# Optimization experiments

Measured on AMD Instinct MI355X. Metric: run time of the kernel, lower is better.

Reference implementation:

```python
import math
import jax, jax.numpy as jnp
from jax import lax
import numpy as np

D_MODEL = 1024
BATCH = 4
SEQ = 4096
DEPTH = 2
DEC_BATCH = 32
DEC_SEQ = 8
PAST_LEN = 16384

A_HEADS = 8
A_HEAD_DIM = 64
A_WIDTH = A_HEADS * A_HEAD_DIM
DILATED_PATTERNS = ((128, 1), (512, 4), (2048, 16))
WIN_MAX = max(w for w, _ in DILATED_PATTERNS)
B_HEADS = 4
B_KEY_DIM = 128
B_VAL_DIM = 128
B_KEY_WIDTH = B_HEADS * B_KEY_DIM
B_VAL_WIDTH = B_HEADS * B_VAL_DIM
HGRN_CHUNK = 64
D_FF = 2816
NORM_EPS = 1e-6
IN_SPLIT_SIZES = (A_WIDTH, A_WIDTH, A_WIDTH, B_KEY_WIDTH, B_KEY_WIDTH, B_VAL_WIDTH, B_VAL_WIDTH)
IN_WIDTH = sum(IN_SPLIT_SIZES)
MIX_WIDTH = A_WIDTH + B_VAL_WIDTH


def rmsnorm(x, g):
    xf = x.astype(jnp.float32)
    y = xf * lax.rsqrt(jnp.mean(xf * xf, axis=-1, keepdims=True) + NORM_EPS)
    return (y * g.astype(jnp.float32)).astype(x.dtype)


def swiglu(x, w_gate, w_up, w_down):
    return (jax.nn.silu(x @ w_gate) * (x @ w_up)) @ w_down


def dilated_window_prompt(q, k, v, window, dilation):
    B, S, H, Dh = q.shape
    steps = window // dilation
    n = S // dilation
    nb = -(-n // steps)
    pad = nb * steps - n

    def to_blocks(t):
        t = t.reshape(B, n, dilation, H, Dh).transpose(0, 2, 1, 3, 4)
        t = jnp.pad(t, ((0, 0), (0, 0), (0, pad), (0, 0), (0, 0)))
        return t.reshape(B, dilation, nb, steps, H, Dh)

    def with_prev(t):
        prev = jnp.pad(t, ((0, 0), (0, 0), (1, 0), (0, 0), (0, 0), (0, 0)))[:, :, :-1]
        return jnp.concatenate([prev, t], axis=3)

    qb = to_blocks(q)
    kw = with_prev(to_blocks(k))
    vw = with_prev(to_blocks(v))
    s = jnp.einsum('brcqhd,brckhd->brchqk', qb, kw).astype(jnp.float32) / math.sqrt(Dh)
    qi = jnp.arange(steps)[:, None]
    ki = jnp.arange(2 * steps)[None, :]
    dist = steps + qi - ki
    band = (dist >= 0) & (dist <= steps)
    exists = (jnp.arange(nb) > 0)[:, None, None] | (ki >= steps)[None]
    mask = band[None] & exists
    s = jnp.where(mask[:, None], s, -jnp.inf)
    lse = jax.nn.logsumexp(s, axis=-1)
    p = jnp.exp(s - lse[..., None])
    o = jnp.einsum('brchqk,brckhd->brcqhd', p, vw.astype(jnp.float32))
    o = o.reshape(B, dilation, nb * steps, H, Dh)[:, :, :n]
    o = o.transpose(0, 2, 1, 3, 4).reshape(B, S, H, Dh)
    lse = lse.transpose(0, 1, 2, 4, 3).reshape(B, dilation, nb * steps, H)[:, :, :n]
    lse = lse.transpose(0, 2, 1, 3).reshape(B, S, H)
    return o, lse


def dilated_window_sample(q, k_all, v_all, window, dilation):
    B, T, H, Dh = q.shape
    N = k_all.shape[1]
    steps = window // dilation
    idx = (N - T + jnp.arange(T))[:, None] - dilation * jnp.arange(steps + 1)[None, :]
    valid = idx >= 0
    idx = jnp.maximum(idx, 0)
    kg = k_all[:, idx]
    vg = v_all[:, idx]
    s = jnp.einsum('bthd,btjhd->bthj', q, kg).astype(jnp.float32) / math.sqrt(Dh)
    s = jnp.where(valid[:, None, :], s, -jnp.inf)
    lse = jax.nn.logsumexp(s, axis=-1)
    p = jnp.exp(s - lse[..., None])
    o = jnp.einsum('bthj,btjhd->bthd', p, vg.astype(jnp.float32))
    return o, lse


def dilated_mixture(outs):
    o = jnp.stack([oi for oi, _ in outs])
    lse = jnp.stack([li for _, li in outs])
    w = jax.nn.softmax(lse, axis=0)
    return jnp.sum(w[..., None] * o, axis=0)


def hgrn2_scan(q, k, v, log_f, s0, chunk):
    B, T, H, K = q.shape
    V = v.shape[-1]
    nc = T // chunk

    def split(t):
        return t.reshape(B, nc, chunk, H, t.shape[-1]).transpose(1, 0, 3, 2, 4)

    causal = jnp.tril(jnp.ones((chunk, chunk), dtype=bool))

    def step(S, xs):
        qc, kc, vc, gc = xs
        G = jnp.cumsum(gc, axis=2)
        o_inter = jnp.einsum('bhck,bhkv->bhcv', qc * jnp.exp(G), S)
        diff = G[:, :, :, None, :] - G[:, :, None, :, :]
        decay = jnp.exp(jnp.where(causal[:, :, None], diff, -jnp.inf))
        A = jnp.einsum('bhtk,bhsk,bhtsk->bhts', qc, kc, decay)
        o = o_inter + jnp.einsum('bhts,bhsv->bhtv', A, vc)
        G_last = G[:, :, -1:, :]
        S_new = jnp.exp(G_last[:, :, 0, :])[..., None] * S + jnp.einsum(
            'bhck,bhcv->bhkv', kc * jnp.exp(G_last - G), vc)
        return S_new, o

    S_fin, o = lax.scan(step, s0, (split(q), split(k), split(v), split(log_f)))
    o = o.transpose(1, 0, 3, 2, 4).reshape(B, T, H, V)
    return o, S_fin


def token_mixing(hn, w_in_l, attn_g_l, lb_l, hgrn_g_l, w_out_l, k_past, v_past, s0):
    B, T, _ = hn.shape
    f32 = jnp.float32
    z = hn @ w_in_l
    split_at = [int(c) for c in np.cumsum(IN_SPLIT_SIZES)[:-1]]
    aq, ak, av, bq, bf, bi, bg = jnp.split(z, split_at, axis=-1)
    aq = aq.reshape(B, T, A_HEADS, A_HEAD_DIM)
    ak = ak.reshape(B, T, A_HEADS, A_HEAD_DIM)
    av = av.reshape(B, T, A_HEADS, A_HEAD_DIM)

    if k_past is None:
        outs = [dilated_window_prompt(aq, ak, av, w, d) for (w, d) in DILATED_PATTERNS]
        keep = min(WIN_MAX, T)
        k_new, v_new = ak[:, T - keep:], av[:, T - keep:]
        s_init = jnp.zeros((B, B_HEADS, B_KEY_DIM, B_VAL_DIM), f32)
    else:
        k_all = jnp.concatenate([k_past.astype(ak.dtype), ak], axis=1)
        v_all = jnp.concatenate([v_past.astype(av.dtype), av], axis=1)
        outs = [dilated_window_sample(aq, k_all, v_all, w, d) for (w, d) in DILATED_PATTERNS]
        k_new, v_new = ak, av
        s_init = s0.astype(f32)
    o_a = rmsnorm(dilated_mixture(outs).reshape(B, T, A_WIDTH), attn_g_l)

    qh = jax.nn.silu(bq.astype(f32)).reshape(B, T, B_HEADS, B_KEY_DIM)
    f = lb_l + (1.0 - lb_l) * jax.nn.sigmoid(bf.astype(f32))
    f = f.reshape(B, T, B_HEADS, B_KEY_DIM)
    log_f = jnp.log(f)
    kh = 1.0 - f
    vh = bi.astype(f32).reshape(B, T, B_HEADS, B_VAL_DIM)
    chunk = HGRN_CHUNK if T % HGRN_CHUNK == 0 else T
    o_b, s_fin = hgrn2_scan(qh, kh, vh, log_f, s_init, chunk)
    o_b = rmsnorm(o_b, hgrn_g_l) * jax.nn.silu(bg.astype(f32).reshape(B, T, B_HEADS, B_VAL_DIM))

    o = jnp.concatenate([o_a, o_b.reshape(B, T, B_VAL_WIDTH)], axis=-1).astype(hn.dtype)
    return o @ w_out_l, k_new, v_new, s_fin


def setup_inputs(seed: int = 0) -> dict:
    key = jax.random.key(seed)
    ks = iter(jax.random.split(key, 32))
    f32 = jnp.float32
    win_buf = min(WIN_MAX, PAST_LEN)

    def w(shape, fan_in):
        return jax.random.normal(next(ks), shape, f32) * fan_in ** -0.5

    def gain(shape):
        return 1.0 + 0.02 * jax.random.normal(next(ks), shape, f32)

    return {
        'x_prompt': jax.random.normal(next(ks), (BATCH, SEQ, D_MODEL), f32),
        'x_sample': jax.random.normal(next(ks), (DEC_BATCH, DEC_SEQ, D_MODEL), f32),
        'cache_attn_k': jax.random.normal(next(ks), (DEPTH, DEC_BATCH, win_buf, A_HEADS, A_HEAD_DIM), f32),
        'cache_attn_v': jax.random.normal(next(ks), (DEPTH, DEC_BATCH, win_buf, A_HEADS, A_HEAD_DIM), f32),
        'state_hgrn': 0.3 * jax.random.normal(next(ks), (DEPTH, DEC_BATCH, B_HEADS, B_KEY_DIM, B_VAL_DIM), f32),
        'ff1_pre_g': gain((DEPTH, D_MODEL)),
        'ff1_w_gate': w((DEPTH, D_MODEL, D_FF), D_MODEL),
        'ff1_w_up': w((DEPTH, D_MODEL, D_FF), D_MODEL),
        'ff1_w_down': w((DEPTH, D_FF, D_MODEL), D_FF),
        'ff1_post_g': gain((DEPTH, D_MODEL)),
        'mix_pre_g': gain((DEPTH, D_MODEL)),
        'w_in': w((DEPTH, D_MODEL, IN_WIDTH), D_MODEL),
        'attn_norm_g': gain((DEPTH, A_WIDTH)),
        'hgrn_lb_logits': 0.5 * jax.random.normal(next(ks), (DEPTH, B_KEY_WIDTH), f32),
        'hgrn_norm_g': gain((DEPTH, B_VAL_DIM)),
        'w_out': w((DEPTH, MIX_WIDTH, D_MODEL), MIX_WIDTH),
        'mix_post_g': gain((DEPTH, D_MODEL)),
        'ff2_pre_g': gain((DEPTH, D_MODEL)),
        'ff2_w_gate': w((DEPTH, D_MODEL, D_FF), D_MODEL),
        'ff2_w_up': w((DEPTH, D_MODEL, D_FF), D_MODEL),
        'ff2_w_down': w((DEPTH, D_FF, D_MODEL), D_FF),
        'ff2_post_g': gain((DEPTH, D_MODEL)),
    }


def reference(x_prompt, x_sample, cache_attn_k, cache_attn_v, state_hgrn,
              ff1_pre_g, ff1_w_gate, ff1_w_up, ff1_w_down, ff1_post_g,
              mix_pre_g, w_in, attn_norm_g, hgrn_lb_logits, hgrn_norm_g, w_out, mix_post_g,
              ff2_pre_g, ff2_w_gate, ff2_w_up, ff2_w_down, ff2_post_g):
    lb_soft = jax.nn.softmax(hgrn_lb_logits.astype(jnp.float32), axis=0)
    lower_bounds = jnp.cumsum(lb_soft, axis=0) - lb_soft[0]

    def layer(x, l, k_past, v_past, s0):
        h = x + 0.5 * rmsnorm(swiglu(rmsnorm(x, ff1_pre_g[l]), ff1_w_gate[l], ff1_w_up[l], ff1_w_down[l]),
                              ff1_post_g[l])
        m, k_new, v_new, s_new = token_mixing(rmsnorm(h, mix_pre_g[l]), w_in[l], attn_norm_g[l],
                                              lower_bounds[l], hgrn_norm_g[l], w_out[l], k_past, v_past, s0)
        h = h + rmsnorm(m, mix_post_g[l])
        h = h + 0.5 * rmsnorm(swiglu(rmsnorm(h, ff2_pre_g[l]), ff2_w_gate[l], ff2_w_up[l], ff2_w_down[l]),
                              ff2_post_g[l])
        return h, k_new, v_new, s_new

    hp, hs = x_prompt, x_sample
    kp_l, vp_l, sp_l, ks_l, vs_l, ss_l = [], [], [], [], [], []
    for l in range(DEPTH):
        hp, kp, vp, sp = layer(hp, l, None, None, None)
        hs, kd, vd, sd = layer(hs, l, cache_attn_k[l], cache_attn_v[l], state_hgrn[l])
        kp_l.append(kp); vp_l.append(vp); sp_l.append(sp)
        ks_l.append(kd); vs_l.append(vd); ss_l.append(sd)
    new_k_prompt = jnp.stack(kp_l)
    new_v_prompt = jnp.stack(vp_l)
    new_state_prompt = jnp.stack(sp_l)
    new_k_sample = jnp.stack(ks_l)
    new_v_sample = jnp.stack(vs_l)
    new_state_sample = jnp.stack(ss_l)
    return (hp, hs, new_k_prompt, new_v_prompt, new_state_prompt, new_k_sample, new_v_sample, new_state_sample)
```

## Files before the change

kernel.hip:

```cpp
#include <hip/hip_runtime.h>
#include <hip/hip_cooperative_groups.h>
#include <cstdio>
#include <cstdint>
namespace cg = cooperative_groups;

#ifndef MK_MULTI
#define MK_MULTI 0
#endif

namespace pg8 {
#define PG8_LAS __attribute__((address_space(3)))
typedef unsigned short bf16_t;
typedef short bf16x8 __attribute__((ext_vector_type(8)));
typedef float f32x4 __attribute__((ext_vector_type(4)));
typedef unsigned u32x4 __attribute__((ext_vector_type(4)));
constexpr int BM = 256, BK = 64, HALF = 128, HTB = HALF * BK * 2  , STAGE_BYTES = 8 * HTB, NXCD = 8, WGM = 8;

__host__ __device__ __forceinline__ int lds_byte(int r, int c) { const int st = (r >> 4) * 2 + (c >> 5), rr = r & 15, cc = c & 31, ob = rr * 64 + cc * 2; return st * 1024 + (ob ^ (((ob >> 9) & 1) << 5)); }
__host__ __device__ __forceinline__ void stage_rc(int b, int& R, int& C) { const int st = b / 1024, sb = b % 1024, swz = sb ^ (((sb >> 9) & 1) << 5); R = (st >> 1) * 16 + swz / 64; C = (st & 1) * 32 + (swz % 64) / 2; }
__host__ __device__ __forceinline__ int perm32(int rho) { const int n = rho >> 4, i = rho & 15; return 8 * (i >> 2) + 4 * n + (i & 3); }

struct Unit { int pm, pn; };
struct Gemm { const bf16_t* A; const bf16_t* Bt; int M, N, K; };

// ... 326 lines not shown
            const float mx = fmaxf(l0, fmaxf(l1, l2));
            float w0 = __expf(l0 - mx), w1 = __expf(l1 - mx), w2 = __expf(l2 - mx);
            const float iw = 1.f / (w0 + w1 + w2); w0 *= iw; w1 *= iw; w2 *= iw;
            const v4u p0 = *((const v4u*)(OP + ((size_t)0 * M + row) * 512) + lane), p1 = *((const v4u*)(OP + ((size_t)1 * M + row) * 512) + lane), p2 = *((const v4u*)(OP + ((size_t)2 * M + row) * 512) + lane);
            a0[0] = w0 * bflo(p0.x) + w1 * bflo(p1.x) + w2 * bflo(p2.x); a0[1] = w0 * bfhi(p0.x) + w1 * bfhi(p1.x) + w2 * bfhi(p2.x);
            a0[2] = w0 * bflo(p0.y) + w1 * bflo(p1.y) + w2 * bflo(p2.y); a0[3] = w0 * bfhi(p0.y) + w1 * bfhi(p1.y) + w2 * bfhi(p2.y);
            a1[0] = w0 * bflo(p0.z) + w1 * bflo(p1.z) + w2 * bflo(p2.z); a1[1] = w0 * bfhi(p0.z) + w1 * bfhi(p1.z) + w2 * bfhi(p2.z);
            a1[2] = w0 * bflo(p0.w) + w1 * bflo(p1.w) + w2 * bflo(p2.w); a1[3] = w0 * bfhi(p0.w) + w1 * bfhi(p1.w) + w2 * bfhi(p2.w);
        }
        float sa = (a0[0] * a0[0] + a0[1] * a0[1]) + (a0[2] * a0[2] + a0[3] * a0[3]) + (a1[0] * a1[0] + a1[1] * a1[1]) + (a1[2] * a1[2] + a1[3] * a1[3]);
        sa = wave_sum(sa);
        const float ra = rsqrtf(sa * (1.f / 512.f) + EPS);
        const f32x4 ag0 = *((const f32x4*)attn_g + 2 * lane), ag1 = *((const f32x4*)attn_g + 2 * lane + 1);
        const f32x4 oa0 = a0 * ag0 * ra, oa1 = a1 * ag1 * ra;
        v4u wa;
        wa.x = pk2(oa0[0], oa0[1]); wa.y = pk2(oa0[2], oa0[3]); wa.z = pk2(oa1[0], oa1[1]); wa.w = pk2(oa1[2], oa1[3]);
        *((v4u*)(O + (size_t)row * D) + lane) = wa;
        if (row >= MP) {
            const f32x4 h0 = *((const f32x4*)(OH + (size_t)row * 512) + 2 * lane), h1 = *((const f32x4*)(OH + (size_t)row * 512) + 2 * lane + 1);
            const f32x4 g0 = *((const f32x4*)(Z + (size_t)row * NIN + SEG_BG) + 2 * lane), g1 = *((const f32x4*)(Z + (size_t)row * NIN + SEG_BG) + 2 * lane + 1);
            float sh = (h0[0] * h0[0] + h0[1] * h0[1]) + (h0[2] * h0[2] + h0[3] * h0[3]) + (h1[0] * h1[0] + h1[1] * h1[1]) + (h1[2] * h1[2] + h1[3] * h1[3]);
#pragma unroll
            for (int o = 1; o < 16; o <<= 1) sh += __shfl_xor(sh, o);
            const float rh = rsqrtf(sh * (1.f / 128.f) + EPS);
            const f32x4 hg0 = *((const f32x4*)hgrn_g + 2 * (lane & 15)), hg1 = *((const f32x4*)hgrn_g + 2 * (lane & 15) + 1);
            const f32x4 ob0 = h0 * hg0 * rh * g0, ob1 = h1 * hg1 * rh * g1;
            v4u wb;
            wb.x = pk2(ob0[0], ob0[1]); wb.y = pk2(ob0[2], ob0[3]); wb.z = pk2(ob1[0], ob1[1]); wb.w = pk2(ob1[2], ob1[3]);
            *((v4u*)(O + (size_t)row * D + 512) + lane) = wb;
        }
    }
}

typedef float f32x2 __attribute__((ext_vector_type(2)));
struct HgIn { f32x4 f, q; float v; };
__device__ __forceinline__ void hg_load(HgIn (&d)[4], const float* Z, int rowbase, int t0, int T, int h, int kq, int vcol) {
#pragma unroll
    for (int i = 0; i < 4; ++i) {
        int t = t0 + i; t = t < T ? t : T - 1;
        const float* zr = Z + (size_t)(rowbase + t) * NIN + h * 128;
        d[i].f = *(const f32x4*)(zr + SEG_BF + kq * 4); d[i].q = *(const f32x4*)(zr + SEG_BQ + kq * 4);
        d[i].v = zr[SEG_BI + vcol];
    }
}
__device__ __forceinline__ void hg_step4(const HgIn (&d)[4], f32x2& Sa, f32x2& Sb, LAS float* scr, int slot0, int lane) {
#pragma unroll
    for (int i = 0; i < 4; ++i) {
        const f32x2 vv = {d[i].v, d[i].v};
        const f32x2 fa = {d[i].f[0], d[i].f[1]}, fb = {d[i].f[2], d[i].f[3]}, qa = {d[i].q[0], d[i].q[1]}, qb = {d[i].q[2], d[i].q[3]};
        Sa = fa * (Sa - vv) + vv; Sb = fb * (Sb - vv) + vv;
        const f32x2 pr = qa * Sa + qb * Sb;
        scr[(slot0 + i) * 64 + lane] = pr[0] + pr[1];
    }
}
template <int BS>
__device__ __forceinline__ void hgrn_task(const float* Z, float* OH, const float* s0, float* sout, int rowbase, int T, int h, int vg, LAS float* scr, int lane) {
    const int kq = lane & 31, g = lane >> 5, vcol = vg * 2 + g;
    f32x2 Sa, Sb;
    Sa[0] = s0 ? s0[(size_t)(kq * 4 + 0) * 128 + vcol] : 0.f; Sa[1] = s0 ? s0[(size_t)(kq * 4 + 1) * 128 + vcol] : 0.f;
    Sb[0] = s0 ? s0[(size_t)(kq * 4 + 2) * 128 + vcol] : 0.f; Sb[1] = s0 ? s0[(size_t)(kq * 4 + 3) * 128 + vcol] : 0.f;
    HgIn A[4], B[4];
    hg_load(A, Z, rowbase, 0, T, h, kq, vcol);
    for (int t0 = 0; t0 < T; t0 += BS) {
#pragma unroll 1
        for (int u = 0; u < BS; u += 8) {
            hg_load(B, Z, rowbase, t0 + u + 4, T, h, kq, vcol);
            hg_step4(A, Sa, Sb, scr, u, lane);
            hg_load(A, Z, rowbase, t0 + u + 8, T, h, kq, vcol);
            hg_step4(B, Sa, Sb, scr, u + 4, lane);
        }
        __builtin_amdgcn_wave_barrier(); LDS_WAIT();
        if (kq < BS) {
            float sum = 0.f;
#pragma unroll 8
            for (int i = 0; i < 32; ++i) sum += scr[kq * 64 + g * 32 + ((i + kq) & 31)];
            OH[(size_t)(rowbase + t0 + kq) * 512 + h * 128 + vcol] = sum;
        }
        __builtin_amdgcn_wave_barrier(); LDS_WAIT();
    }
    sout[(size_t)(kq * 4 + 0) * 128 + vcol] = Sa[0]; sout[(size_t)(kq * 4 + 1) * 128 + vcol] = Sa[1];
    sout[(size_t)(kq * 4 + 2) * 128 + vcol] = Sb[0]; sout[(size_t)(kq * 4 + 3) * 128 + vcol] = Sb[1];
}

typedef short bf16x8 __attribute__((ext_vector_type(8)));
typedef float f32x16 __attribute__((ext_vector_type(16)));
typedef float f32x2_t __attribute__((ext_vector_type(2))); typedef __bf16 bf16x2_t __attribute__((ext_vector_type(2)));
__device__ __forceinline__ unsigned cvtpk(float lo, float hi) { f32x2_t v = {lo, hi}; bf16x2_t b = __builtin_convertvector(v, bf16x2_t); return __builtin_bit_cast(unsigned, b); }
#define MFMA32(a, b, c) __builtin_amdgcn_mfma_f32_32x32x16_bf16((a), (b), (c), 0, 0, 0)
__device__ __forceinline__ void attn_unit(int u, const bf16* QB, const bf16* KB, const bf16* VB, bf16* OP, float* LSE, LAS unsigned char* vimg, int lane) {
    const int h = u & 7; int t = u >> 3; const int tile = t & 127; t >>= 7; const int p = t % 3, b = t / 3;
    const int sh = 2 * p, r = tile >> (7 - sh), qt = tile & ((128 >> sh) - 1);
    const int c = lane & 31, hi = lane >> 5;
    const int qrow = b * SEQ + ((32 * qt + c) << sh) + r;
    bf16x8 qf[4];
#pragma unroll
    for (int ks = 0; ks < 4; ++ks) qf[ks] = *(const bf16x8*)(QB + (size_t)qrow * 512 + h * 64 + ks * 16 + hi * 8);
    f32x16 o0, o1;
#pragma unroll
    for (int i = 0; i < 16; ++i) { o0[i] = 0.f; o1[i] = 0.f; }
    float m = -INFINITY, l = 0.f;
    const int pr = (c & 0x13) | ((c & 8) >> 1) | ((c & 4) << 1);
    const int kt0 = (qt >= 4) ? 0 : 4 - qt;
    const int kb0 = 32 * qt - 128;
    const bf16* kbase = KB + h * 64 + hi * 8; const bf16* vbase = VB + h * 64 + hi * 8;
    bf16x8 kf[2][4], vf[2][4];
#define ATT_LOAD(KT, BUF) do { const int kb_ = kb0 + 32 * (KT); const size_t kr_ = (size_t)(b * SEQ + ((kb_ + pr) << sh) + r) * 512, vr_ = (size_t)(b * SEQ + ((kb_ + c) << sh) + r) * 512; \
        _Pragma("unroll") for (int ks = 0; ks < 4; ++ks) kf[BUF][ks] = *(const bf16x8*)(kbase + kr_ + ks * 16); \
        _Pragma("unroll") for (int ks = 0; ks < 4; ++ks) vf[BUF][ks] = *(const bf16x8*)(vbase + vr_ + ks * 16); } while (0)
#pragma unroll
    for (int kt = 0; kt < 5; ++kt) {
        if (kt == kt0) ATT_LOAD(kt, kt & 1);
        if (kt >= kt0) {
            if (kt < 4) ATT_LOAD(kt + 1, (kt + 1) & 1);
            f32x16 s;
#pragma unroll
            for (int i = 0; i < 16; ++i) s[i] = 0.f;
#pragma unroll
            for (int ks = 0; ks < 4; ++ks) s = MFMA32(kf[kt & 1][ks], qf[ks], s);
#pragma unroll
            for (int ks = 0; ks < 4; ++ks)
#pragma unroll
                for (int e = 0; e < 8; ++e) *(LAS short*)(vimg + (ks * 16 + hi * 8 + e) * 80 + c * 2) = vf[kt & 1][ks][e];
            if (kt == 0) {
#pragma unroll
                for (int i = 0; i < 16; ++i) { const int ko = 16 * (i >> 3) + 8 * hi + (i & 7); s[i] = (ko >= c) ? s[i] : -INFINITY; }
            } else if (kt == 4) {
#pragma unroll
                for (int i = 0; i < 16; ++i) { const int ko = 16 * (i >> 3) + 8 * hi + (i & 7); s[i] = (ko <= c) ? s[i] : -INFINITY; }
            }
            float tmax = s[0];
#pragma unroll
            for (int i = 1; i < 16; ++i) tmax = fmaxf(tmax, s[i]);
            tmax = fmaxf(tmax, __shfl_xor(tmax, 32));
            const float mn = fmaxf(m, tmax), alpha = __expf(m - mn);
            float ls = 0.f;
#pragma unroll
            for (int i = 0; i < 16; ++i) { s[i] = __expf(s[i] - mn); ls += s[i]; }
            ls += __shfl_xor(ls, 32);
            l = l * alpha + ls; m = mn;
#pragma unroll
            for (int i = 0; i < 16; ++i) { o0[i] *= alpha; o1[i] *= alpha; }
            bf16x8 pf[2];
#pragma unroll
            for (int s2 = 0; s2 < 2; ++s2) { v4u w; w.x = cvtpk(s[8 * s2 + 0], s[8 * s2 + 1]); w.y = cvtpk(s[8 * s2 + 2], s[8 * s2 + 3]); w.z = cvtpk(s[8 * s2 + 4], s[8 * s2 + 5]); w.w = cvtpk(s[8 * s2 + 6], s[8 * s2 + 7]);
                pf[s2] = __builtin_bit_cast(bf16x8, w); }
            __builtin_amdgcn_wave_barrier(); LDS_WAIT();
#pragma unroll
            for (int s2 = 0; s2 < 2; ++s2) {
                const bf16x8 a0 = *(const LAS bf16x8*)(vimg + c * 80 + (16 * s2 + 8 * hi) * 2);
                const bf16x8 a1 = *(const LAS bf16x8*)(vimg + (32 + c) * 80 + (16 * s2 + 8 * hi) * 2);
                o0 = MFMA32(a0, pf[s2], o0); o1 = MFMA32(a1, pf[s2], o1);
            }
            __builtin_amdgcn_wave_barrier(); LDS_WAIT();
        }
    }
#undef ATT_LOAD
    const float inv = 1.f / l;
    bf16* orow = OP + ((size_t)p * M + qrow) * 512 + h * 64;
#pragma unroll
    for (int gq = 0; gq < 4; ++gq) {
        unsigned long long w0 = (unsigned long long)cvtpk(o0[4 * gq] * inv, o0[4 * gq + 1] * inv) | ((unsigned long long)cvtpk(o0[4 * gq + 2] * inv, o0[4 * gq + 3] * inv) << 32);
        unsigned long long w1 = (unsigned long long)cvtpk(o1[4 * gq] * inv, o1[4 * gq + 1] * inv) | ((unsigned long long)cvtpk(o1[4 * gq + 2] * inv, o1[4 * gq + 3] * inv) << 32);
        *(unsigned long long*)(orow + 8 * gq + 4 * hi) = w0;
        *(unsigned long long*)(orow + 32 + 8 * gq + 4 * hi) = w1;
    }
    if (hi == 0) LSE[((size_t)p * M + qrow) * 8 + h] = m + __logf(l);
}

__device__ __forceinline__ const float* skv_ptr(int b, int idx, int h, int seg, const float* Z, const float* cache, int l) {
    if (idx >= 2048) return Z + (size_t)(MP + b * 8 + (idx - 2048)) * NIN + seg + h * 64;
    return cache + ((((size_t)l * 32 + b) * 2048 + idx) * 8 + h) * 64;
}
__device__ __forceinline__ v4u aent(float c, const float* p) { v4u e; e.x = __builtin_bit_cast(unsigned, c); e.y = 0u; const unsigned long long a = (unsigned long long)p; e.z = (unsigned)a; e.w = (unsigned)(a >> 32); return e; }
__device__ __forceinline__ float dot64(const f32x4 (&q)[16], const float* kp) {
    float a0 = 0.f, a1 = 0.f, a2 = 0.f, a3 = 0.f;
#pragma unroll
    for (int i = 0; i < 16; ++i) { const f32x4 k = *((const f32x4*)kp + i); a0 = fmaf(q[i][0], k[0], a0); a1 = fmaf(q[i][1], k[1], a1); a2 = fmaf(q[i][2], k[2], a2); a3 = fmaf(q[i][3], k[3], a3); }
    return (a0 + a1) + (a2 + a3);
}
__device__ __forceinline__ void attn_sample_item(int it, int l, const float* Z, const float* ck, const float* cv, bf16* OP, float* LSE, LAS v4u* scr, int lane) {
    const int p = it % 3, h = (it / 3) & 7, rs = it / 24, b = rs >> 3, pos = 2048 + (rs & 7), row = MP + rs, d = 1 << (2 * p);
    float s0, sa, sb;
    const int ia = pos - d * (1 + lane), ib = pos - d * (65 + lane);
    {
        const float* qp = Z + (size_t)row * NIN + SEG_Q + h * 64;
        f32x4 q[16];
#pragma unroll
        for (int i = 0; i < 16; ++i) q[i] = *((const f32x4*)qp + i);
        s0 = dot64(q, skv_ptr(b, pos, h, SEG_K, Z, ck, l));
        sa = dot64(q, skv_ptr(b, ia, h, SEG_K, Z, ck, l));
        sb = dot64(q, skv_ptr(b, ib, h, SEG_K, Z, ck, l));
    }
    const float m = fmaxf(s0, wave_max(fmaxf(sa, sb)));
    const float e0 = __expf(s0 - m), ea = __expf(sa - m), eb = __expf(sb - m);
    const float lsum = e0 + wave_sum(ea + eb), inv = 1.f / lsum;
    const float* vself = skv_ptr(b, pos, h, SEG_V, Z, cv, l);
    scr[1 + lane] = aent(ea * inv, skv_ptr(b, ia, h, SEG_V, Z, cv, l));
    scr[65 + lane] = aent(eb * inv, skv_ptr(b, ib, h, SEG_V, Z, cv, l));
    if (lane < 4) scr[lane == 0 ? 0 : 128 + lane] = aent(lane == 0 ? e0 * inv : 0.f, vself);
    __builtin_amdgcn_wave_barrier(); LDS_WAIT();
    const int ks = lane >> 4, c4 = (lane & 15) * 4;
    f32x4 acc = {0.f, 0.f, 0.f, 0.f};
#pragma unroll 11
    for (int i = 0; i < 33; ++i) { const v4u e = scr[4 * i + ks]; const float* vp = (const float*)(((unsigned long long)e.w << 32) | e.z);
        const f32x4 v = *(const f32x4*)(vp + c4); acc = acc + v * __builtin_bit_cast(float, e.x); }
#pragma unroll
    for (int i = 0; i < 4; ++i) { acc[i] += __shfl_xor(acc[i], 16); acc[i] += __shfl_xor(acc[i], 32); }
    if (lane < 16) *(unsigned long long*)(OP + ((size_t)p * M + row) * 512 + h * 64 + c4) = (unsigned long long)cvtpk(acc[0], acc[1]) | ((unsigned long long)cvtpk(acc[2], acc[3]) << 32);
    if (lane == 0) LSE[((size_t)p * M + row) * 8 + h] = m + __logf(lsum);
    __builtin_amdgcn_wave_barrier(); LDS_WAIT();
}

__device__ __forceinline__ void hg_pass_a(int unit, const float* Z, float* U, float* DEC, LAS unsigned char* img, int lane) {
    const int kh = unit & 1, vh = (unit >> 1) & 1, cg = unit >> 2, c = cg & 63, seq = cg >> 6, h = seq & 3, b = seq >> 2;
    const size_t rowbase = (size_t)b * SEQ + c * 64;
    const float* zf = Z + rowbase * NIN + SEG_BF + h * 128 + kh * 64 + lane;
    const float* zv = Z + rowbase * NIN + SEG_BI + h * 128 + vh * 64 + lane;
    LAS unsigned char* imk = img; LAS unsigned char* imv = img + 9216;
    {
        float fv[64]; float tot = 0.f;
#pragma unroll
        for (int t = 0; t < 64; ++t) { fv[t] = zf[(size_t)t * NIN]; }
#pragma unroll
        for (int t = 0; t < 64; ++t) tot += __logf(fv[t]);
        float g = 0.f;
#pragma unroll
        for (int t8 = 0; t8 < 8; ++t8) {
            float kk[8];
#pragma unroll
            for (int j = 0; j < 8; ++j) { const float f = fv[t8 * 8 + j]; g += __logf(f); kk[j] = (1.f - f) * __expf(tot - g); }
            v4u w; w.x = cvtpk(kk[0], kk[1]); w.y = cvtpk(kk[2], kk[3]); w.z = cvtpk(kk[4], kk[5]); w.w = cvtpk(kk[6], kk[7]);
            *(LAS v4u*)(imk + lane * 144 + t8 * 16) = w;
        }
        if (vh == 0) DEC[(size_t)cg * 128 + kh * 64 + lane] = __expf(tot);
    }
    {
#pragma unroll
        for (int t8 = 0; t8 < 8; ++t8) {
            float vv[8];
#pragma unroll
            for (int j = 0; j < 8; ++j) vv[j] = zv[(size_t)(t8 * 8 + j) * NIN];
            v4u w; w.x = cvtpk(vv[0], vv[1]); w.y = cvtpk(vv[2], vv[3]); w.z = cvtpk(vv[4], vv[5]); w.w = cvtpk(vv[6], vv[7]);
            *(LAS v4u*)(imv + lane * 144 + t8 * 16) = w;
        }
    }
    __builtin_amdgcn_wave_barrier(); LDS_WAIT();
    const int cc = lane & 31, hi = lane >> 5;
#pragma unroll
    for (int vt = 0; vt < 2; ++vt)
#pragma unroll
        for (int kt = 0; kt < 2; ++kt) {
            f32x16 acc;
#pragma unroll
            for (int i = 0; i < 16; ++i) acc[i] = 0.f;
#pragma unroll
            for (int ts = 0; ts < 4; ++ts) {
                const bf16x8 a = *(const LAS bf16x8*)(imv + (vt * 32 + cc) * 144 + (16 * ts + 8 * hi) * 2);
                const bf16x8 bb = *(const LAS bf16x8*)(imk + (kt * 32 + cc) * 144 + (16 * ts + 8 * hi) * 2);
                acc = MFMA32(a, bb, acc);
            }
            float* up = U + ((size_t)cg * 128 + vh * 64 + vt * 32) * 128 + kh * 64 + kt * 32 + cc;
#pragma unroll
            for (int i = 0; i < 16; ++i) up[(size_t)((i & 3) + 8 * (i >> 2) + 4 * hi) * 128] = acc[i];
        }
    __builtin_amdgcn_wave_barrier(); LDS_WAIT();
}
__device__ __forceinline__ void hg_pass_b(const float* __restrict__ U, const float* __restrict__ DEC, bf16* __restrict__ SPREV, float* __restrict__ sfin, int gtid, int nthr) {
    for (int e = gtid * 2; e < 16 * 16384; e += nthr * 2) {
        const int seq = e >> 14, v = (e >> 7) & 127, k = e & 127;
        f32x2 S = {0.f, 0.f};
        const size_t eo = (size_t)v * 128 + k;
#pragma unroll 8
        for (int c = 0; c < 64; ++c) {
            const size_t cg = (size_t)seq * 64 + c;
            const f32x2 u = *(const f32x2*)(U + cg * 16384 + eo), dd = *(const f32x2*)(DEC + cg * 128 + k);
            *(unsigned*)(SPREV + cg * 16384 + eo) = cvtpk(S[0], S[1]);
            S = dd * S + u;
        }
        sfin[(size_t)seq * 16384 + (size_t)k * 128 + v] = S[0];
        sfin[(size_t)seq * 16384 + (size_t)(k + 1) * 128 + v] = S[1];
    }
}
constexpr int PC_QT = 0, PC_Q1 = 17408, PC_K0 = 26112, PC_K1 = 34816, PC_VT = 52224, PC_AM = 70656, PC_PRE = 79872, PC_RED = 81920;
__device__ __forceinline__ float exp_c(float x) { return __expf(fminf(x, 80.f)); }
__device__ __forceinline__ void hg_pass_c(int cg, const float* Z, const bf16* SPREV, const float* hgrn_g, bf16* O, LAS unsigned char* lds, int tid) {
    const int c = cg & 63, seq = cg >> 6, h = seq & 3, b = seq >> 2;
    const size_t rowbase = (size_t)b * SEQ + c * 64;
    const int kd = tid & 127, tq = tid >> 7, lane = tid & 63, wave = tid >> 6, cc = lane & 31, hi = lane >> 5;
    LAS float* PRE = (LAS float*)(lds + PC_PRE); LAS float* RED = (LAS float*)(lds + PC_RED);
    {
        const float* zr = Z + (rowbase + tq * 16) * NIN + h * 128 + kd;
        float fv[16], cs[16]; float run = 0.f;
#pragma unroll
        for (int j = 0; j < 16; ++j) fv[j] = zr[(size_t)j * NIN + SEG_BF];
#pragma unroll
        for (int j = 0; j < 16; ++j) { run += __logf(fv[j]); cs[j] = run; }
        PRE[tq * 128 + kd] = run;
        {
            float vv[16];
#pragma unroll
            for (int j = 0; j < 16; ++j) vv[j] = zr[(size_t)j * NIN + SEG_BI];
            v4u w0, w1; w0.x = cvtpk(vv[0], vv[1]); w0.y = cvtpk(vv[2], vv[3]); w0.z = cvtpk(vv[4], vv[5]); w0.w = cvtpk(vv[6], vv[7]);
            w1.x = cvtpk(vv[8], vv[9]); w1.y = cvtpk(vv[10], vv[11]); w1.z = cvtpk(vv[12], vv[13]); w1.w = cvtpk(vv[14], vv[15]);
            *(LAS v4u*)(lds + PC_VT + kd * 144 + tq * 32) = w0; *(LAS v4u*)(lds + PC_VT + kd * 144 + tq * 32 + 16) = w1;
        }
        __syncthreads();
        const float p0 = PRE[kd], p1 = PRE[128 + kd], p2 = PRE[256 + kd];
        const float pre = (tq > 0 ? p0 : 0.f) + (tq > 1 ? p1 : 0.f) + (tq > 2 ? p2 : 0.f);
        const float g31 = p0 + p1;
#pragma unroll
        for (int j = 0; j < 16; ++j) {
            const int t = tq * 16 + j;
            const float g = pre + cs[j], q = zr[(size_t)j * NIN + SEG_BQ], kk = 1.f - fv[j];
            *(LAS unsigned short*)(lds + PC_QT + t * 272 + kd * 2) = (unsigned short)cvtpk(q * __expf(g), 0.f);
            *(LAS unsigned short*)(lds + PC_K1 + t * 272 + kd * 2) = (unsigned short)cvtpk(kk * exp_c(g31 - g), 0.f);
            if (tq >= 2) *(LAS unsigned short*)(lds + PC_Q1 + (t - 32) * 272 + kd * 2) = (unsigned short)cvtpk(q * __expf(g - g31), 0.f);
            else         *(LAS unsigned short*)(lds + PC_K0 + t * 272 + kd * 2) = (unsigned short)cvtpk(kk * exp_c(-g), 0.f);
        }
    }
    __syncthreads();
    if (wave < 3) {
        const int st = (wave == 2) ? 1 : 0, tt = (wave == 0) ? 0 : 1;
        LAS unsigned char* kim = lds + (wave == 0 ? PC_K0 : PC_K1) + (wave == 2 ? 32 * 272 : 0);
        LAS unsigned char* qim = lds + (wave == 0 ? PC_QT : PC_Q1);
        f32x16 acc;
#pragma unroll
        for (int i = 0; i < 16; ++i) acc[i] = 0.f;
#pragma unroll
        for (int ks = 0; ks < 8; ++ks) {
            const bf16x8 a = *(const LAS bf16x8*)(kim + cc * 272 + (16 * ks + 8 * hi) * 2);
            const bf16x8 bq = *(const LAS bf16x8*)(qim + cc * 272 + (16 * ks + 8 * hi) * 2);
            acc = MFMA32(a, bq, acc);
        }
        if (wave != 1) {
#pragma unroll
            for (int i = 0; i < 16; ++i) { const int sl = (i & 3) + 8 * (i >> 2) + 4 * hi; acc[i] = (sl <= cc) ? acc[i] : 0.f; }
        }
#pragma unroll
        for (int gq = 0; gq < 4; ++gq)
            *(LAS unsigned long long*)(lds + PC_AM + (tt * 32 + cc) * 144 + (st * 32 + 8 * gq + 4 * hi) * 2) =
                (unsigned long long)cvtpk(acc[4 * gq], acc[4 * gq + 1]) | ((unsigned long long)cvtpk(acc[4 * gq + 2], acc[4 * gq + 3]) << 32);
    }
    __syncthreads();
    {
        const int vt = wave >> 1, tt = wave & 1;
        f32x16 acc;
#pragma unroll
        for (int i = 0; i < 16; ++i) acc[i] = 0.f;
        const bf16* sp = SPREV + (size_t)cg * 16384 + (size_t)(vt * 32 + cc) * 128 + 8 * hi;
#pragma unroll
        for (int ks = 0; ks < 8; ++ks) {
            const bf16x8 a = *(const bf16x8*)(sp + 16 * ks);
            const bf16x8 bq = *(const LAS bf16x8*)(lds + PC_QT + (tt * 32 + cc) * 272 + (16 * ks + 8 * hi) * 2);
            acc = MFMA32(a, bq, acc);
        }
#pragma unroll
        for (int ss = 0; ss < 4; ++ss) {
            if (ss < 2 || tt == 1) {
                const bf16x8 a = *(const LAS bf16x8*)(lds + PC_VT + (vt * 32 + cc) * 144 + (16 * ss + 8 * hi) * 2);
                const bf16x8 ba = *(const LAS bf16x8*)(lds + PC_AM + (tt * 32 + cc) * 144 + (16 * ss + 8 * hi) * 2);
                acc = MFMA32(a, ba, acc);
            }
        }
        float ssq = 0.f;
#pragma unroll
        for (int i = 0; i < 16; ++i) ssq += acc[i] * acc[i];
        ssq += __shfl_xor(ssq, 32);
        if (hi == 0) RED[vt * 64 + tt * 32 + cc] = ssq;
        __syncthreads();
        const int t = tt * 32 + cc;
        const float rstd = rsqrtf((RED[t] + RED[64 + t] + RED[128 + t] + RED[192 + t]) * (1.f / 128.f) + EPS);
        const size_t row = rowbase + t;
#pragma unroll
        for (int gq = 0; gq < 4; ++gq) {
            const int v0 = vt * 32 + 8 * gq + 4 * hi;
            const f32x4 gate = *(const f32x4*)(Z + row * NIN + SEG_BG + h * 128 + v0), gg = *(const f32x4*)(hgrn_g + v0);
            const float x0 = acc[4 * gq] * rstd * gg[0] * gate[0], x1 = acc[4 * gq + 1] * rstd * gg[1] * gate[1], x2 = acc[4 * gq + 2] * rstd * gg[2] * gate[2], x3 = acc[4 * gq + 3] * rstd * gg[3] * gate[3];
            *(unsigned long long*)(O + row * D + 512 + h * 128 + v0) = (unsigned long long)cvtpk(x0, x1) | ((unsigned long long)cvtpk(x2, x3) << 32);
        }
    }
    __syncthreads();
}

template <int K>
__device__ __forceinline__ void small_gemm(const bf16* A, const bf16* Bt, float* Y, LAS unsigned char* lds, int bx, int G, int tid) {
    const int lane = tid & 63, wave = tid >> 6, cc = lane & 31, hi = lane >> 5;
    constexpr int NS = K / 16 / 8;
    for (int w = bx; w < 256; w += G) {
        const int rt = w >> 5, ct = w & 31;
        const bf16* ap = A + (size_t)(MP + rt * 32 + cc) * K + wave * NS * 16 + 8 * hi;
        const bf16* bp = Bt + (size_t)(ct * 32 + cc) * K + wave * NS * 16 + 8 * hi;
        f32x16 acc;
#pragma unroll
        for (int i = 0; i < 16; ++i) acc[i] = 0.f;
#pragma unroll
        for (int ks = 0; ks < NS; ++ks) {
            const bf16x8 a = *(const bf16x8*)(ap + 16 * ks), bb = *(const bf16x8*)(bp + 16 * ks);
            acc = MFMA32(a, bb, acc);
        }
        LAS float* red = (LAS float*)lds;
#pragma unroll
        for (int i = 0; i < 16; ++i) red[wave * 1024 + i * 64 + lane] = acc[i];
        __syncthreads();
#pragma unroll
        for (int e2 = 0; e2 < 2; ++e2) {
            const int ei = tid + 512 * e2; float sum = 0.f;
#pragma unroll
            for (int ww = 0; ww < 8; ++ww) sum += red[ww * 1024 + ei];
            const int i = ei >> 6, ln = ei & 63, row = (i & 3) + 8 * (i >> 2) + 4 * (ln >> 5), col = ln & 31;
            Y[(size_t)(MP + rt * 32 + row) * D + ct * 32 + col] = sum;
        }
        __syncthreads();
    }
}

#define XB_TMO      128
#define XB_XCNT(j)  (256  + 64 * (j))
#define XB_XSUB(j)  (1280 + 64 * (j))
#define XB_XGEN(j)  (2304 + 64 * (j))
#define XB_TOP      3328
#define XB_TOPGEN   3392
#define XCD_BAR_WORDS 3456
#define XB_SPIN_CAP (1u << 18)

__device__ __forceinline__ unsigned xb_ld(unsigned* p)              { return __hip_atomic_load(p, __ATOMIC_RELAXED, __HIP_MEMORY_SCOPE_AGENT); }
__device__ __forceinline__ unsigned xb_add(unsigned* p, unsigned v) { return __hip_atomic_fetch_add(p, v, __ATOMIC_RELAXED, __HIP_MEMORY_SCOPE_AGENT); }
__device__ __forceinline__ unsigned xb_xcc_id() { return (unsigned)__builtin_amdgcn_s_getreg((3 << 11) | 20) & 0xFu; }
#define XB_SPIN(cond, bar) do { unsigned _sp = 0; while (cond) { __builtin_amdgcn_s_sleep(1); \
    if ((++_sp & 255u) == 0u) { if (xb_ld(&(bar)[XB_TMO])) break; if (_sp > XB_SPIN_CAP) { atomicAdd(&(bar)[XB_TMO], 1u); break; } } } } while (0)

struct XcdBarrier {
    unsigned* bar; unsigned x;
    volatile LAS unsigned* st;
};

__device__ __forceinline__ XcdBarrier xcd_barrier_post(unsigned* bar, volatile LAS unsigned* st) {
    XcdBarrier b; b.bar = bar; b.x = xb_xcc_id(); b.st = st;
    if (threadIdx.x == 0) (void)xb_add(&bar[XB_XCNT(b.x)], 1u);
    return b;
}
__device__ __forceinline__ void xcd_barrier_complete(unsigned* bar, unsigned x, unsigned& nloc, unsigned& nx) {
    const unsigned G = gridDim.x * gridDim.y * gridDim.z;
    unsigned sum, cnt, mine, sp = 0u;
    for (;;) {
        sum = 0u; cnt = 0u; mine = 0u;
#pragma unroll
        for (unsigned j = 0; j < 16; ++j) { const unsigned c = xb_ld(&bar[XB_XCNT(j)]); sum += c; cnt += (c > 0u) ? 1u : 0u; mine = (j == x) ? c : mine; }
        if (sum == G) break;
        __builtin_amdgcn_s_sleep(1);
        if ((++sp & 255u) == 0u) { if (xb_ld(&bar[XB_TMO])) break; if (sp > XB_SPIN_CAP) { atomicAdd(&bar[XB_TMO], 1u); break; } }
    }
    nloc = mine > 0u ? mine : 1u; nx = cnt > 0u ? cnt : 1u;
}

__device__ __forceinline__ void xcd_barrier(const XcdBarrier& b) {
    asm volatile("s_waitcnt vmcnt(0)" ::: "memory");
    __syncthreads();
    if (threadIdx.x == 0) {
        unsigned* bar = b.bar;
        __builtin_amdgcn_s_waitcnt(0);
        unsigned nloc = b.st[0], nx = b.st[1];
        if (nloc == 0u) { xcd_barrier_complete(bar, b.x, nloc, nx); b.st[0] = nloc; b.st[1] = nx; }
        const unsigned old = xb_add(&bar[XB_XSUB(b.x)], 1u);
        const unsigned gen = old / nloc;
        if (old + 1u == (gen + 1u) * nloc) {
            __builtin_amdgcn_fence(__ATOMIC_RELEASE, "agent");
            asm volatile("s_waitcnt vmcnt(0)" ::: "memory");
            const unsigned og = xb_add(&bar[XB_TOP], 1u);
            const unsigned tg = og / nx;
            if (og + 1u == (tg + 1u) * nx) xb_add(&bar[XB_TOPGEN], 1u);
            else XB_SPIN(xb_ld(&bar[XB_TOPGEN]) == tg, bar);
            __builtin_amdgcn_fence(__ATOMIC_ACQUIRE, "agent");
            xb_add(&bar[XB_XGEN(b.x)], 1u);
            asm volatile("s_waitcnt vmcnt(0)" ::: "memory");
        } else {
            XB_SPIN(xb_ld(&bar[XB_XGEN(b.x)]) == gen, bar);
            __builtin_amdgcn_fence(__ATOMIC_ACQUIRE, "agent");
            asm volatile("s_waitcnt vmcnt(0)" ::: "memory");
        }
    }
    __syncthreads();
// ... 2 lines not shown
struct Args { const float* in[22]; float* out; unsigned char* ws; int ph_lo, ph_hi; };
constexpr int N_PHASES = 25;

__global__ void __launch_bounds__(NWAVES * 64, 2) mk_fwd(Args args) {
    extern __shared__ __attribute__((aligned(16))) unsigned char lds_raw[];
    LAS unsigned char* lds = (LAS unsigned char*)lds_raw;
    const int G = gridDim.x, bx = blockIdx.x, NGW = G * NWAVES;
#define FRESH() int tid_ = threadIdx.x; asm volatile("" : "+v"(tid_)); const int tid = tid_, lane = tid & 63, wave = __builtin_amdgcn_readfirstlane(tid >> 6), gw = bx * NWAVES + wave; (void)tid; (void)lane; (void)gw;
    unsigned char* ws = args.ws;
    float* LB = (float*)(ws + WS_LB);
    bf16* Wb = (bf16*)(ws + WS_W);
    bf16* XN = (bf16*)(ws + WS_XN); bf16* OB = (bf16*)(ws + WS_O); bf16* HID = (bf16*)(ws + WS_HID);
    float* Y = (float*)(ws + WS_Y); float* HR = (float*)(ws + WS_H); float* Z = (float*)(ws + WS_Z);
    float* OH = (float*)(ws + WS_OH);
    bf16* QB = (bf16*)(ws + WS_QB); bf16* OPB = (bf16*)(ws + WS_OP); float* LSE = (float*)(ws + WS_LSE);
    float* UU = (float*)(ws + WS_U); float* DEC = (float*)(ws + WS_DEC); bf16* SPREV = (bf16*)(ws + WS_SPREV);
    float* out = args.out;
    const int lo = args.ph_lo, hi = args.ph_hi;
#define IN(k) (lo <= (k) && (k) < hi)
#define SEAM(k) do { if (IN(k) && IN((k) + 1)) { if ((k) == 0) cg::this_grid().sync(); else xcd_barrier(xbar); } } while (0)
    volatile LAS unsigned* MISC = (volatile LAS unsigned*)(lds + LDS_MISC);
    if (threadIdx.x < 2) MISC[threadIdx.x] = 0u;
    __syncthreads();
    XcdBarrier xbar = xcd_barrier_post((unsigned*)(ws + WS_BAR), MISC);

    if (IN(0)) {
        FRESH();
        LAS float* scr = (LAS float*)(lds + wave * 16384);
        constexpr int I_FF = (D / 64) * (FF / 32), I_DN = (FF / 64) * (D / 32), I_IN = (D / 64) * (NIN / 32), I_OUT = (D / 64) * (D / 32);
        constexpr int I_LAYER = 4 * I_FF + 2 * I_DN + I_IN + I_OUT;
        for (int it = gw; it < 2 * I_LAYER; it += NGW) {
            const int l = it / I_LAYER; int r = it % I_LAYER;
            bf16* wl = Wb + (size_t)l * W_LAYER;
            if (r < I_FF) { p0_transpose_item(args.in[6] + (size_t)l * D * FF, D, FF, wl + W_G1, 1, scr, r, lane); continue; } r -= I_FF;
            if (r < I_FF) { p0_transpose_item(args.in[7] + (size_t)l * D * FF, D, FF, wl + W_G1, 2, scr, r, lane); continue; } r -= I_FF;
            if (r < I_DN) { p0_transpose_item(args.in[8] + (size_t)l * D * FF, FF, D, wl + W_D1, 0, scr, r, lane); continue; } r -= I_DN;
            if (r < I_IN) { p0_transpose_item(args.in[11] + (size_t)l * D * NIN, D, NIN, wl + W_IN, 0, scr, r, lane); continue; } r -= I_IN;
            if (r < I_OUT) { p0_transpose_item(args.in[15] + (size_t)l * D * D, D, D, wl + W_OUT, 0, scr, r, lane); continue; } r -= I_OUT;
            if (r < I_FF) { p0_transpose_item(args.in[18] + (size_t)l * D * FF, D, FF, wl + W_G2, 1, scr, r, lane); continue; } r -= I_FF;
            if (r < I_FF) { p0_transpose_item(args.in[19] + (size_t)l * D * FF, D, FF, wl + W_G2, 2, scr, r, lane); continue; } r -= I_FF;
            p0_transpose_item(args.in[20] + (size_t)l * D * FF, FF, D, wl + W_D2, 0, scr, r, lane);
        }
        if (bx == 0) {
            const float* lg = args.in[13];
            const float x0 = lg[tid], x1 = lg[512 + tid];
            LB[tid] = 0.f; LB[512 + tid] = 1.f / (1.f + __expf(x0 - x1));
        }
        row_phase<false>(args.in[0], args.in[1], nullptr, nullptr, 0.f, nullptr, args.in[5], XN, gw, NGW, lane);
    }
    SEAM(0);

#pragma unroll 1
    for (int l = 0; l < 2; ++l) {
        const int pb = 1 + 12 * l;
        const bf16* wl = Wb + (size_t)l * W_LAYER;
        if (IN(pb + 0)) {
            pg8::Gemm g{XN, wl + W_G1, M, 2 * FF, D}; pg8::StaticOrder S; S.init(M, 2 * FF, G, bx);
            EpiSwiglu E{HID};
            pg8::gemm_phase<EpiSwiglu, pg8::StaticOrder, true, true>(lds, g, S, E);
        }
        SEAM(pb + 0);
        if (IN(pb + 1)) {
            { FRESH(); small_gemm<FF>(HID, wl + W_D1, Y, lds, bx, G, tid); }
            pg8::Gemm g{HID, wl + W_D1, MP, D, FF}; pg8::StaticOrder S; S.init(MP, D, G, bx);
            EpiF32 E{Y, D};
            pg8::gemm_phase<EpiF32, pg8::StaticOrder, true, true>(lds, g, S, E);
        }
        SEAM(pb + 1);
        if (IN(pb + 2)) {
            FRESH();
            if (l == 0) row_phase<true>(args.in[0], args.in[1], Y, args.in[9] + l * D, 0.5f, HR, args.in[10] + l * D, XN, gw, NGW, lane);
            else        row_phase<true>(HR, nullptr, Y, args.in[9] + l * D, 0.5f, HR, args.in[10] + l * D, XN, gw, NGW, lane);
        }
        SEAM(pb + 2);
        if (IN(pb + 3)) {
            pg8::Gemm g{XN, wl + W_IN, M, NIN, D}; pg8::StaticOrder S; S.init(M, NIN, G, bx);
            EpiMix E{Z, LB + l * 512, out, l, QB};
            pg8::gemm_phase<EpiMix, pg8::StaticOrder, true, true>(lds, g, S, E);
        }
        SEAM(pb + 3);
        if (IN(pb + 4)) {
            FRESH();
            LAS unsigned char* wl_ = lds + wave * WLDS;
            for (int u = gw; u < 4096; u += NGW) hg_pass_a(u, Z, UU, DEC, wl_, lane);
            {
                constexpr int NU = 4 * 3 * 128 * 8;
                const int per = (NU + NGW - 1) / NGW, u0 = gw * per, u1 = (u0 + per < NU) ? u0 + per : NU;
                for (int u = u0; u < u1; ++u) attn_unit(u, QB, QB + (size_t)MP * 512, QB + (size_t)2 * MP * 512, OPB, LSE, wl_, lane);
            }
            for (int it = gw; it < MS * 24; it += NGW) attn_sample_item(it, l, Z, args.in[2], args.in[3], OPB, LSE, (LAS v4u*)wl_, lane);
            for (int task = gw; task < 8192; task += NGW) {
                const int b = task >> 8, h = (task >> 6) & 3, vg = task & 63;
                const size_t so = ((size_t)(l * 32 + b) * 4 + h) * 16384;
                hgrn_task<8>(Z, OH, args.in[4] + so, out + OFF_SS + so, MP + b * 8, 8, h, vg, (LAS float*)wl_, lane);
            }
        }
        SEAM(pb + 4);
        if (IN(pb + 5)) { FRESH(); hg_pass_b(UU, DEC, SPREV, out + OFF_SP + (size_t)l * 16 * 16384, bx * (NWAVES * 64) + tid, G * NWAVES * 64); }
        SEAM(pb + 5);
        if (IN(pb + 6)) {
            FRESH();
            for (int cg = bx; cg < 1024; cg += G) hg_pass_c(cg, Z, SPREV, args.in[14] + l * 128, OB, lds, tid);
            r3_phase(OPB, LSE, OH, Z, args.in[12] + l * 512, args.in[14] + l * 128, OB, gw, NGW, lane);
        }
        SEAM(pb + 6);
        if (IN(pb + 7)) {
            { FRESH(); small_gemm<D>(OB, wl + W_OUT, Y, lds, bx, G, tid); }
            pg8::Gemm g{OB, wl + W_OUT, MP, D, D}; pg8::StaticOrder S; S.init(MP, D, G, bx);
            EpiF32 E{Y, D};
            pg8::gemm_phase<EpiF32, pg8::StaticOrder, true, true>(lds, g, S, E);
        }
        SEAM(pb + 7);
        if (IN(pb + 8)) { FRESH(); row_phase<true>(HR, nullptr, Y, args.in[16] + l * D, 1.0f, HR, args.in[17] + l * D, XN, gw, NGW, lane); }
        SEAM(pb + 8);
        if (IN(pb + 9)) {
            pg8::Gemm g{XN, wl + W_G2, M, 2 * FF, D}; pg8::StaticOrder S; S.init(M, 2 * FF, G, bx);
            EpiSwiglu E{HID};
            pg8::gemm_phase<EpiSwiglu, pg8::StaticOrder, true, true>(lds, g, S, E);
        }
        SEAM(pb + 9);
        if (IN(pb + 10)) {
            { FRESH(); small_gemm<FF>(HID, wl + W_D2, Y, lds, bx, G, tid); }
            pg8::Gemm g{HID, wl + W_D2, MP, D, FF}; pg8::StaticOrder S; S.init(MP, D, G, bx);
            EpiF32 E{Y, D};
            pg8::gemm_phase<EpiF32, pg8::StaticOrder, true, true>(lds, g, S, E);
        }
        SEAM(pb + 10);
        if (IN(pb + 11)) {
            FRESH();
            if (l == 0) row_phase<true>(HR, nullptr, Y, args.in[21] + l * D, 0.5f, HR, args.in[5] + D, XN, gw, NGW, lane);
            else        row_phase<true>(HR, nullptr, Y, args.in[21] + l * D, 0.5f, out + OFF_Y, nullptr, nullptr, gw, NGW, lane);
        }
        SEAM(pb + 11);
    }
#undef IN
#undef SEAM
}

extern "C" void kernel_launch(void* const* d_in, const int* in_sizes, int n_in, void* d_out, int out_size, void* d_ws, size_t ws_size, hipStream_t stream) {
    static int grid = 0;
    if (grid == 0) {
        if (n_in != 22 || ws_size < WS_END) { fprintf(stderr, "kernel_launch: n_in %d ws %zu (need %zu)\n", n_in, ws_size, (size_t)WS_END); grid = -1; return; }
        int dev = 0, cus = 0, per_cu = 0;
        (void)hipGetDevice(&dev);
        (void)hipDeviceGetAttribute(&cus, hipDeviceAttributeMultiprocessorCount, dev);
        if (hipFuncSetAttribute((const void*)mk_fwd, hipFuncAttributeMaxDynamicSharedMemorySize, LDS_BYTES) != hipSuccess) { fprintf(stderr, "kernel_launch: hipFuncSetAttribute failed\n"); grid = -1; return; }
        if (hipOccupancyMaxActiveBlocksPerMultiprocessor(&per_cu, (const void*)mk_fwd, NWAVES * 64, LDS_BYTES) != hipSuccess || per_cu < 1) { fprintf(stderr, "kernel_launch: occupancy query says %d\n", per_cu); per_cu = 1; }
        (void)hipGetLastError();
        grid = cus * (per_cu > 1 ? 1 : per_cu);
        fprintf(stderr, "kernel_launch: grid %d (cus %d per_cu %d)\n", grid, cus, per_cu);
    }
    if (grid < 0) return;
    if (hipMemsetAsync((char*)d_ws + WS_BAR, 0, 16384, stream) != hipSuccess) { fprintf(stderr, "kernel_launch: memset failed\n"); return; }
    Args a{};
    for (int i = 0; i < 22; ++i) a.in[i] = (const float*)d_in[i];
    a.out = (float*)d_out; a.ws = (unsigned char*)d_ws;
#if MK_MULTI
    for (int p = 0; p < N_PHASES; ++p) {
        a.ph_lo = p; a.ph_hi = p + 1;
        void* kargs[] = {&a};
        hipError_t e = hipLaunchCooperativeKernel((const void*)mk_fwd, dim3(grid), dim3(NWAVES * 64), kargs, LDS_BYTES, stream);
        if (e != hipSuccess) { fprintf(stderr, "kernel_launch: launch %d failed: %s\n", p, hipGetErrorString(e)); break; }
    }
#else
    a.ph_lo = 0; a.ph_hi = N_PHASES;
    void* kargs[] = {&a};
    hipError_t e = hipLaunchCooperativeKernel((const void*)mk_fwd, dim3(grid), dim3(NWAVES * 64), kargs, LDS_BYTES, stream);
    if (e != hipSuccess) fprintf(stderr, "kernel_launch: cooperative launch failed: %s (grid %d)\n", hipGetErrorString(e), grid);
#endif
}
```

Baseline: 2.651 ms.

## Split mixer phase waves between prompt and decode work, add fast HGRN decode task

```diff
diff --git a/kernel.hip b/kernel.hip
--- a/kernel.hip
+++ b/kernel.hip
@@ -432,6 +432,40 @@
     sout[(size_t)(kq * 4 + 2) * 128 + vcol] = Sb[0]; sout[(size_t)(kq * 4 + 3) * 128 + vcol] = Sb[1];
 }
 
+__device__ __forceinline__ void hgrn_sample_task(int task, int l, const float* Z, float* OH, const float* s_in, float* s_out, LAS float* scr, int lane) {
+    const int b = task >> 6, h = (task >> 4) & 3, vq = task & 15;
+    const int kq = lane & 31, g = lane >> 5, vc0 = (vq * 2 + g) * 4;
+    const size_t so = ((size_t)(l * 32 + b) * 4 + h) * 16384;
+    f32x4 S[4];
+#pragma unroll
+    for (int k = 0; k < 4; ++k) S[k] = *(const f32x4*)(s_in + so + (size_t)(kq * 4 + k) * 128 + vc0);
+    f32x4 fv[8], qv[8], vv[8];
+#pragma unroll
+    for (int t = 0; t < 8; ++t) {
+        const float* zr = Z + (size_t)(MP + b * 8 + t) * NIN + h * 128;
+        fv[t] = *(const f32x4*)(zr + SEG_BF + kq * 4); qv[t] = *(const f32x4*)(zr + SEG_BQ + kq * 4); vv[t] = *(const f32x4*)(zr + SEG_BI + vc0);
+    }
+#pragma unroll
+    for (int t = 0; t < 8; ++t) {
+        f32x4 pr = {0.f, 0.f, 0.f, 0.f};
+#pragma unroll
+        for (int k = 0; k < 4; ++k) { S[k] = (S[k] - vv[t]) * fv[t][k] + vv[t]; pr = pr + S[k] * qv[t][k]; }
+#pragma unroll
+        for (int v = 0; v < 4; ++v) scr[(t * 4 + v) * 64 + lane] = pr[v];
+    }
+    __builtin_amdgcn_wave_barrier(); LDS_WAIT();
+    {
+        const int t = lane >> 3, g2 = (lane >> 2) & 1, v = lane & 3;
+        float sum = 0.f;
+#pragma unroll 8
+        for (int i = 0; i < 32; ++i) sum += scr[(t * 4 + v) * 64 + g2 * 32 + ((i + lane) & 31)];
+        OH[(size_t)(MP + b * 8 + t) * 512 + h * 128 + (vq * 2 + g2) * 4 + v] = sum;
+    }
+#pragma unroll
+    for (int k = 0; k < 4; ++k) *(f32x4*)(s_out + so + (size_t)(kq * 4 + k) * 128 + vc0) = S[k];
+    __builtin_amdgcn_wave_barrier(); LDS_WAIT();
+}
+
 typedef short bf16x8 __attribute__((ext_vector_type(8)));
 typedef float f32x16 __attribute__((ext_vector_type(16)));
 typedef float f32x2_t __attribute__((ext_vector_type(2))); typedef __bf16 bf16x2_t __attribute__((ext_vector_type(2)));
@@ -551,9 +585,16 @@
     __builtin_amdgcn_wave_barrier(); LDS_WAIT();
     const int ks = lane >> 4, c4 = (lane & 15) * 4;
     f32x4 acc = {0.f, 0.f, 0.f, 0.f};
-#pragma unroll 11
-    for (int i = 0; i < 33; ++i) { const v4u e = scr[4 * i + ks]; const float* vp = (const float*)(((unsigned long long)e.w << 32) | e.z);
-        const f32x4 v = *(const f32x4*)(vp + c4); acc = acc + v * __builtin_bit_cast(float, e.x); }
+#pragma unroll
+    for (int hb = 0; hb < 2; ++hb) {
+        f32x4 vb[17]; float cf[17];
+#pragma unroll
+        for (int j = 0; j < 17; ++j) { const int i = hb * 17 + j; if (i < 33) { const v4u e = scr[4 * i + ks]; const float* vp = (const float*)(((unsigned long long)e.w << 32) | e.z);
+            vb[j] = *(const f32x4*)(vp + c4); cf[j] = __builtin_bit_cast(float, e.x); } }
+        asm volatile("" ::: "memory");
+#pragma unroll
+        for (int j = 0; j < 17; ++j) { if (hb * 17 + j < 33) acc = acc + vb[j] * cf[j]; }
+    }
 #pragma unroll
     for (int i = 0; i < 4; ++i) { acc[i] += __shfl_xor(acc[i], 16); acc[i] += __shfl_xor(acc[i], 32); }
     if (lane < 16) *(unsigned long long*)(OP + ((size_t)p * M + row) * 512 + h * 64 + c4) = (unsigned long long)cvtpk(acc[0], acc[1]) | ((unsigned long long)cvtpk(acc[2], acc[3]) << 32);
@@ -568,17 +609,17 @@
     const float* zv = Z + rowbase * NIN + SEG_BI + h * 128 + vh * 64 + lane;
     LAS unsigned char* imk = img; LAS unsigned char* imv = img + 9216;
     {
-        float fv[64]; float tot = 0.f;
+        float fv[64], lg[64]; float tot = 0.f;
 #pragma unroll
         for (int t = 0; t < 64; ++t) { fv[t] = zf[(size_t)t * NIN]; }
 #pragma unroll
-        for (int t = 0; t < 64; ++t) tot += __logf(fv[t]);
+        for (int t = 0; t < 64; ++t) { lg[t] = __logf(fv[t]); tot += lg[t]; }
         float g = 0.f;
 #pragma unroll
         for (int t8 = 0; t8 < 8; ++t8) {
             float kk[8];
 #pragma unroll
-            for (int j = 0; j < 8; ++j) { const float f = fv[t8 * 8 + j]; g += __logf(f); kk[j] = (1.f - f) * __expf(tot - g); }
+            for (int j = 0; j < 8; ++j) { const float f = fv[t8 * 8 + j]; g += lg[t8 * 8 + j]; kk[j] = (1.f - f) * __expf(tot - g); }
             v4u w; w.x = cvtpk(kk[0], kk[1]); w.y = cvtpk(kk[2], kk[3]); w.z = cvtpk(kk[4], kk[5]); w.w = cvtpk(kk[6], kk[7]);
             *(LAS v4u*)(imk + lane * 144 + t8 * 16) = w;
         }
@@ -743,10 +784,15 @@
         f32x16 acc;
 #pragma unroll
         for (int i = 0; i < 16; ++i) acc[i] = 0.f;
-#pragma unroll
-        for (int ks = 0; ks < NS; ++ks) {
-            const bf16x8 a = *(const bf16x8*)(ap + 16 * ks), bb = *(const bf16x8*)(bp + 16 * ks);
-            acc = MFMA32(a, bb, acc);
+        constexpr int HB = (NS + 1) / 2;
+#pragma unroll
+        for (int hb = 0; hb < 2; ++hb) {
+            bf16x8 af[HB], bfr[HB];
+#pragma unroll
+            for (int j = 0; j < HB; ++j) { const int ks = hb * HB + j; if (ks < NS) { af[j] = *(const bf16x8*)(ap + 16 * ks); bfr[j] = *(const bf16x8*)(bp + 16 * ks); } }
+            asm volatile("" ::: "memory");
+#pragma unroll
+            for (int j = 0; j < HB; ++j) { const int ks = hb * HB + j; if (ks < NS) acc = MFMA32(af[j], bfr[j], acc); }
         }
         LAS float* red = (LAS float*)lds;
 #pragma unroll
@@ -915,17 +961,19 @@
         if (IN(pb + 4)) {
             FRESH();
             LAS unsigned char* wl_ = lds + wave * WLDS;
-            for (int u = gw; u < 4096; u += NGW) hg_pass_a(u, Z, UU, DEC, wl_, lane);
-            {
-                constexpr int NU = 4 * 3 * 128 * 8;
-                const int per = (NU + NGW - 1) / NGW, u0 = gw * per, u1 = (u0 + per < NU) ? u0 + per : NU;
+            constexpr int NU = 4 * 3 * 128 * 8, NU_A = NU / 6 * 5;
+            const int NR = G * 4;
+            if (wave < 4) {
+                const int ia = bx * 4 + wave;
+                for (int u = ia; u < 4096; u += NR) hg_pass_a(u, Z, UU, DEC, wl_, lane);
+                const int per = (NU_A + NR - 1) / NR, u0 = ia * per, u1 = (u0 + per < NU_A) ? u0 + per : NU_A;
                 for (int u = u0; u < u1; ++u) attn_unit(u, QB, QB + (size_t)MP * 512, QB + (size_t)2 * MP * 512, OPB, LSE, wl_, lane);
-            }
-            for (int it = gw; it < MS * 24; it += NGW) attn_sample_item(it, l, Z, args.in[2], args.in[3], OPB, LSE, (LAS v4u*)wl_, lane);
-            for (int task = gw; task < 8192; task += NGW) {
-                const int b = task >> 8, h = (task >> 6) & 3, vg = task & 63;
-                const size_t so = ((size_t)(l * 32 + b) * 4 + h) * 16384;
-                hgrn_task<8>(Z, OH, args.in[4] + so, out + OFF_SS + so, MP + b * 8, 8, h, vg, (LAS float*)wl_, lane);
+            } else {
+                const int ib = bx * 4 + (wave - 4);
+                for (int it = ib; it < MS * 24; it += NR) attn_sample_item(it, l, Z, args.in[2], args.in[3], OPB, LSE, (LAS v4u*)wl_, lane);
+                for (int task = ib; task < 2048; task += NR) hgrn_sample_task(task, l, Z, OH, args.in[4], out + OFF_SS, (LAS float*)wl_, lane);
+                const int per = (NU - NU_A + NR - 1) / NR, u0 = NU_A + ib * per, u1 = (u0 + per < NU) ? u0 + per : NU;
+                for (int u = u0; u < u1; ++u) attn_unit(u, QB, QB + (size_t)MP * 512, QB + (size_t)2 * MP * 512, OPB, LSE, wl_, lane);
             }
         }
         SEAM(pb + 4);
```

New measurement: 2.538 ms. 1.04x faster.
